# Kernel optimization log

Measured on AMD Instinct MI355X. Metric: run time of the kernel, lower is better.

## Reference

```python
"""Hybrid streaming-encoder residual block (1 layer) with two parallel token mixers merged by
Griffin-style per-channel sigmoid gates.

  h   = x + W_out( sigmoid(gA) * P_A(branch_A) + sigmoid(gB) * P_B(branch_B) ),  branches on RMSNorm(x)
  out = RMSNorm_final(h)

Branch A: chunked gMLP spatial gating unit (128-position blocks, 8 channel groups, chunk-causal
          block-lower-triangular 128x128 position mixing), widened with a SiLU gate path.
Branch B: forgetting attention (FoX), 8 heads x 128, per-frame causal, logits biased by the
          cumulative sum of per-head log forget gates; swept in 128-query blocks; SiLU gate path.

Inputs : x (BATCH, SEQ, D_MODEL) float32 plus learned parameters.
Output : (BATCH, SEQ, D_MODEL).
"""
import math
import jax, jax.numpy as jnp
from jax import lax
import numpy as np

D_MODEL = 1024
BATCH = 8
SEQ = 4096
DEPTH = 1

CHUNK = 64
SGU_BLOCK = 128
Q_BLOCK = 128
E_A = D_MODEL
A_GROUPS = 8
A_GROUP_DIM = E_A // A_GROUPS
FOX_HEADS = 8
FOX_HEAD_DIM = D_MODEL // FOX_HEADS
E_B = FOX_HEADS * FOX_HEAD_DIM
EPS = 1e-6
NEG_INF = -1e30
SPLITS = (E_A, E_A, E_A, E_B, E_B, E_B, E_B, FOX_HEADS, D_MODEL, D_MODEL)
N_IN = sum(SPLITS)


def rmsnorm(x, g):
    xf = x.astype(jnp.float32)
    y = xf * lax.rsqrt(jnp.mean(xf * xf, axis=-1, keepdims=True) + EPS)
    return (y * g.astype(jnp.float32)).astype(x.dtype)


def sgu_branch(u, v, z, ln_g, ln_b, w_s, b_s):
    """Chunked gMLP spatial gating: u * (W_s LN(v) + b) * silu(z).  u, v, z: (B, S, E_A)."""
    B, S, _ = v.shape
    nb = S // SGU_BLOCK
    vg = v.reshape(B, nb, SGU_BLOCK, A_GROUPS, A_GROUP_DIM).astype(jnp.float32)
    mu = jnp.mean(vg, axis=-1, keepdims=True)
    var = jnp.mean(jnp.square(vg - mu), axis=-1, keepdims=True)
    vn = (vg - mu) * lax.rsqrt(var + EPS)
    vn = (vn * ln_g.reshape(A_GROUPS, A_GROUP_DIM) + ln_b.reshape(A_GROUPS, A_GROUP_DIM)).astype(v.dtype)
    pos = jnp.arange(SGU_BLOCK)
    mask = (pos[:, None] // CHUNK) >= (pos[None, :] // CHUNK)
    ws = jnp.where(mask[None], w_s, jnp.zeros_like(w_s))
    y = jnp.einsum('gts,bnsgc->bntgc', ws, vn) + b_s.T[None, None, :, :, None]
    y = y.reshape(B, S, E_A)
    return u * y * jax.nn.silu(z)


def fox_branch(q, k, v, z, f_logit, b_f):
    """Forgetting attention. q,k,v,z: (B, S, E_B); f_logit: (B, S, H)."""
    B, S, _ = q.shape
    to_heads = lambda t: t.reshape(B, S, FOX_HEADS, FOX_HEAD_DIM).transpose(0, 2, 1, 3)
    qh, kh, vh = to_heads(q), to_heads(k), to_heads(v)
    log_f = jax.nn.log_sigmoid((f_logit + b_f).astype(jnp.float32))
    c = jnp.cumsum(log_f.transpose(0, 2, 1), axis=-1)
    scale = 1.0 / math.sqrt(FOX_HEAD_DIM)
    outs = []
    for i in range(S // Q_BLOCK):
        s0 = i * Q_BLOCK
        end = s0 + Q_BLOCK
        qb, kb, vb = qh[:, :, s0:end], kh[:, :, :end], vh[:, :, :end]
        logits = jnp.einsum('bhqd,bhkd->bhqk', qb, kb).astype(jnp.float32) * scale
        logits = logits + c[:, :, s0:end, None] - c[:, :, None, :end]
        mask = (s0 + jnp.arange(Q_BLOCK))[:, None] >= jnp.arange(end)[None, :]
        logits = jnp.where(mask[None, None], logits, NEG_INF)
        p = jax.nn.softmax(logits, axis=-1).astype(vb.dtype)
        outs.append(jnp.einsum('bhqk,bhkd->bhqd', p, vb))
    o = jnp.concatenate(outs, axis=2).transpose(0, 2, 1, 3).reshape(B, S, E_B)
    return o * jax.nn.silu(z)


def setup_inputs(seed: int = 0) -> dict:
    key = jax.random.key(seed)
    ks = jax.random.split(key, 16)
    nrm = lambda k, shape, s: jax.random.normal(k, shape, jnp.float32) * s
    return {
        "x": nrm(ks[0], (BATCH, SEQ, D_MODEL), 1.0),
        "norm1_g": 1.0 + nrm(ks[1], (D_MODEL,), 0.02),
        "w_in": nrm(ks[2], (D_MODEL, N_IN), D_MODEL ** -0.5),
        "sgu_ln_g": 1.0 + nrm(ks[3], (E_A,), 0.02),
        "sgu_ln_b": nrm(ks[4], (E_A,), 0.02),
        "w_spatial": nrm(ks[5], (A_GROUPS, SGU_BLOCK, SGU_BLOCK), SGU_BLOCK ** -0.5),
        "b_spatial": 1.0 + nrm(ks[6], (A_GROUPS, SGU_BLOCK), 0.02),
        "b_forget": 3.0 + nrm(ks[7], (FOX_HEADS,), 0.5),
        "b_gate": nrm(ks[8], (2, D_MODEL), 0.02),
        "w_proj_a": nrm(ks[9], (E_A, D_MODEL), E_A ** -0.5),
        "w_proj_b": nrm(ks[10], (E_B, D_MODEL), E_B ** -0.5),
        "w_out": nrm(ks[11], (D_MODEL, D_MODEL), D_MODEL ** -0.5),
        "norm_f_g": 1.0 + nrm(ks[12], (D_MODEL,), 0.02),
    }


def reference(x, norm1_g, w_in, sgu_ln_g, sgu_ln_b, w_spatial, b_spatial, b_forget,
              b_gate, w_proj_a, w_proj_b, w_out, norm_f_g):
    h = x
    for _ in range(DEPTH):
        xn = rmsnorm(h, norm1_g)
        proj = jnp.einsum('bsd,dn->bsn', xn, w_in)
        idx = list(np.cumsum(SPLITS)[:-1])
        u_a, v_a, z_a, q, k, v, z_b, f_logit, g_a, g_b = jnp.split(proj, idx, axis=-1)
        a = sgu_branch(u_a, v_a, z_a, sgu_ln_g, sgu_ln_b, w_spatial, b_spatial)
        o = fox_branch(q, k, v, z_b, f_logit, b_forget)
        merged = (jax.nn.sigmoid(g_a + b_gate[0]) * jnp.einsum('bse,ed->bsd', a, w_proj_a)
                  + jax.nn.sigmoid(g_b + b_gate[1]) * jnp.einsum('bse,ed->bsd', o, w_proj_b))
        h = h + jnp.einsum('bsd,de->bse', merged, w_out)
    return rmsnorm(h, norm_f_g)
```

## Files before the change

### kernel.hip

```cpp
#include <hip/hip_runtime.h>
#include <hip/hip_cooperative_groups.h>
#include <cstdio>
#include <cstdint>
#include <cmath>
namespace cg = cooperative_groups;
namespace pg8 {
#define PG8_LAS __attribute__((address_space(3)))
typedef unsigned short bf16_t;
typedef short bf16x8 __attribute__((ext_vector_type(8)));
typedef float f32x4 __attribute__((ext_vector_type(4)));
typedef unsigned u32x4 __attribute__((ext_vector_type(4)));
constexpr int BM = 256, BK = 64, HALF = 128, HTB = HALF * BK * 2  , STAGE_BYTES = 8 * HTB, NXCD = 8, WGM = 8;

__host__ __device__ __forceinline__ int lds_byte(int r, int c) { const int st = (r >> 4) * 2 + (c >> 5), rr = r & 15, cc = c & 31, ob = rr * 64 + cc * 2; return st * 1024 + (ob ^ (((ob >> 9) & 1) << 5)); }
__host__ __device__ __forceinline__ void stage_rc(int b, int& R, int& C) { const int st = b / 1024, sb = b % 1024, swz = sb ^ (((sb >> 9) & 1) << 5); R = (st >> 1) * 16 + swz / 64; C = (st & 1) * 32 + (swz % 64) / 2; }
__host__ __device__ __forceinline__ int perm32(int rho) { const int n = rho >> 4, i = rho & 15; return 8 * (i >> 2) + 4 * n + (i & 3); }

struct Unit { int pm, pn; };
struct Gemm { const bf16_t* A; const bf16_t* Bt; int M, N, K; };

struct StaticOrder {
    int nM, nN, nwg, G, c;
    __host__ __device__ void init(int M, int N, int G_, int c_) { nM = M / BM; nN = N / BM; nwg = nM * nN; G = G_; c = c_; }
    __host__ __device__ bool next(int i, Unit& u) const {
// ... 354 lines not shown
        bf16x8 b0 = *reinterpret_cast<const bf16x8*>(a);
        bf16x8 b1 = *reinterpret_cast<const bf16x8*>(a + 32 * 256);
        p0 = __builtin_amdgcn_mfma_f32_32x32x16_bf16(b0, qr[d0], p0, 0, 0, 0);
        p1 = __builtin_amdgcn_mfma_f32_32x32x16_bf16(b1, qr[d0], p1, 0, 0, 0); }
}
template <int VB>
__device__ __forceinline__ void pv_tile(f32x16* o, int vb0, bf16x8 pa0, bf16x8 pa1, bf16x8 pa2, bf16x8 pa3) {
#define TRRD(dst, off) asm volatile("ds_read_b64_tr_b16 %0, %1 offset:%2" : "=&v"(dst) : "v"(vb0), "i"(off) : "memory")
#define VF(l, h) (bf16x8){l[0], l[1], l[2], l[3], h[0], h[1], h[2], h[3]}
#define PV_R(d0, ks, PA, PB) do { s16x4 l0, h0, l1, h1, m0, n0, m1, n1;                                                                \
        constexpr int b_ = VB * SHM_V + v_rd_off(d0, ks, 0), c_ = VB * SHM_V + v_rd_off(d0 + 1, ks, 0);                               \
        TRRD(l0, b_); TRRD(h0, b_ + 2048); TRRD(m0, c_); TRRD(n0, c_ + 2048); TRRD(l1, b_ + 4096); TRRD(h1, b_ + 6144); TRRD(m1, c_ + 4096); TRRD(n1, c_ + 6144); \
        asm volatile("s_waitcnt lgkmcnt(0)" ::: "memory"); SBAR();                                                                   \
        o[d0]     = __builtin_amdgcn_mfma_f32_32x32x16_bf16(PA, VF(l0, h0), o[d0], 0, 0, 0);                                          \
        o[d0 + 1] = __builtin_amdgcn_mfma_f32_32x32x16_bf16(PA, VF(m0, n0), o[d0 + 1], 0, 0, 0);                                      \
        o[d0]     = __builtin_amdgcn_mfma_f32_32x32x16_bf16(PB, VF(l1, h1), o[d0], 0, 0, 0);                                          \
        o[d0 + 1] = __builtin_amdgcn_mfma_f32_32x32x16_bf16(PB, VF(m1, n1), o[d0 + 1], 0, 0, 0); } while (0)
    PV_R(0, 0, pa0, pa1); PV_R(0, 2, pa2, pa3); PV_R(2, 0, pa0, pa1); PV_R(2, 2, pa2, pa3);
#undef PV_R
#undef VF
#undef TRRD
}

struct BlockRef { const bf16* Q; const bf16* K; const bf16* V; bf16* O; const bf16* Z; const float* C; int P0; };
struct Seam { bf16x8 qr[8]; bf16x8 st_v0, st_v1, st_k0, st_k1; };
__device__ __forceinline__ void fill_cb(const float* C, int P0, char* cb) {
    const int n = P0 + QB; const float ref = C[P0];
    for (int i = threadIdx.x * 4; i < n; i += 2048) { const f32x4 c = *(const f32x4*)(C + i); u32x4 o0, o1;
#pragma unroll
        for (int j = 0; j < 4; ++j) { const float x = (ref - c[j]) * INV_SCALE; const unsigned u1 = __float_as_uint(x) & 0xffff0000u; const float r1 = x - __uint_as_float(u1);
            const unsigned u2 = __float_as_uint(r1) & 0xffff0000u; const float r2 = r1 - __uint_as_float(u2); const unsigned u3 = cvtpk(r2, 0.f) & 0xffffu;
            const unsigned w0 = (u1 >> 16) | u2, w1 = u3;
            if (j < 2) { o0[2 * j] = w0; o0[2 * j + 1] = w1; } else { o1[2 * (j - 2)] = w0; o1[2 * (j - 2) + 1] = w1; } }
        *(u32x4*)(cb + (size_t)i * 8) = o0; *(u32x4*)(cb + (size_t)i * 8 + 16) = o1; }
}
#define ROWK(p, k0, rr) ((p) + (size_t)((k0) + (rr)) * KP + sc)
#define VMW() asm volatile("s_waitcnt vmcnt(0)" ::: "memory")
#define VMWN(n) asm volatile("s_waitcnt vmcnt(%0)" :: "i"(n) : "memory")
#define SLOAD_H(Kp, Vp, k0) do { S.st_v0 = load8(ROWK(Vp, k0, sr)); S.st_v1 = load8(ROWK(Vp, k0, 32 + sr));              \
                         S.st_k0 = load8(ROWK(Kp, k0, sr)); S.st_k1 = load8(ROWK(Kp, k0, 32 + sr)); } while (0)
#define OPQ_TID() int t_ = threadIdx.x; asm volatile("" : "+v"(t_)); const int sr_ = t_ >> 4, sc_ = (t_ & 15) * 8
#define SWRITE_HK(bf) do { OPQ_TID(); const int kws_ = KSWZ(sr_, sc_ * 2); *(bf16x8*)(K_lds + (bf) * SHM_K + kws_) = S.st_k0; *(bf16x8*)(K_lds + (bf) * SHM_K + kws_ + 32 * 256) = S.st_k1; } while (0)
#define SWRITE_HV(bf) do { OPQ_TID(); const int vst0_ = v_st(sr_, sc_), vst1_ = v_st(32 + sr_, sc_); *(bf16x8*)(V_lds + (bf) * SHM_V + vst0_) = S.st_v0; *(bf16x8*)(V_lds + (bf) * SHM_V + vst1_) = S.st_v1; } while (0)
#define SWRITE_H(bf) do { SWRITE_HV(bf); SWRITE_HK(bf); } while (0)
__device__ __forceinline__ void fox_prime(const BlockRef& cur, char* lds, char* cbcur, Seam& S) {
    const int tid = threadIdx.x, wid = __builtin_amdgcn_readfirstlane(tid >> 6), lane = tid & 63, r32 = lane & 31, hi = lane >> 5;
    const int sr = tid >> 4, sc = (tid & 15) * 8; char* K_lds = lds + 2 * SHM_V;
    for (int d0 = 0; d0 < 8; ++d0) S.qr[d0] = load8(cur.Q + (size_t)(wid * QBLK + r32) * QP + d0 * 16 + hi * 8);
    SLOAD_H(cur.K, cur.V, cur.P0 + QB - KVBLK); VMW(); SWRITE_HK(0);
    fill_cb(cur.C, cur.P0, cbcur);
    __syncthreads();
}
__device__ __forceinline__ void fox_block(const BlockRef& cur, const BlockRef& nxt, char* lds, char* cbcur, char* cbnxt, Seam& S) {
    const int tid = threadIdx.x, wid = __builtin_amdgcn_readfirstlane(tid >> 6), lane = tid & 63, r32 = lane & 31, hi = lane >> 5;
    const int W = 1 << 30;
    const int NT = (cur.P0 + QB) / KVBLK;
    const int qlo = cur.P0 + wid * QBLK, qm = qlo + r32 - 4 * hi;
    char* V_lds = lds; char* K_lds = lds + 2 * SHM_V;
    float* ws = (float*)(lds + LDS_WS_OFF) + wid * 64; float* li_l = ws, * al_l = ws + 32;
    float m_reg = -1e30f, l_reg = 0; f32x16 o[4] = {};
    const int sr = tid >> 4, sc = (tid & 15) * 8;
    const int vb0 = (int)(uintptr_t)V_lds + v_rd_base(lane);
    const bf16* Kh = cur.K; const bf16* Vh = cur.V;
    const char* cbl = cbcur + 8 * r32;
#define RESC(a) do { if (__any((a) < 1.f)) { if (hi == 0) al_l[r32] = (a); asm volatile("s_waitcnt lgkmcnt(0)" ::: "memory");              \
                     for (int d_ = 0; d_ < 4; ++d_) for (int r = 0; r < 16; ++r) o[d_][r] *= al_l[crow(r, hi)]; } } while (0)
#define KBASE(t) ((NT - 1 - (t)) * KVBLK)
#define MASKT(P0_, P1_, t) do { const int kb_ = KBASE(t); if (kb_ + KVBLK - 1 > qlo) mask_tile(P0_, P1_, qm - kb_, (unsigned)W); } while (0)
    constexpr int NQL = 8;
#define SEAM_K0() do { VMWN(NQL); SWRITE_HK(0); SBAR(); } while (0)
    f32x16 pA0, pA1, pB0, pB1; float mnA, mnB, alA, alB; bf16x8 pa0, pa1, pa2, pa3;
    SWRITE_HV(0); SBAR();
    if (NT > 1) { SLOAD_H(Kh, Vh, KBASE(1)); }
    SBAR(); qkt<0>(pA0, pA1, K_lds, cbl + 8 * KBASE(0), r32, hi, S.qr);
    MASKT(pA0, pA1, 0); partialSM(pA0, pA1, m_reg, mnA, alA);
    if (NT > 1) { VMW(); SWRITE_H(1); }
    __syncthreads();
#define HALF_STEP(PX0, PX1, mnX, alX, PY0, PY1, alY, t, KB, VB, SB) do {                                                      \
        SBAR(); if ((t) + 1 < NT) { SLOAD_H(Kh, Vh, KBASE((t) + 1)); SBAR(); }     \
        qkt<KB>(PX0, PX1, K_lds, cbl + 8 * KBASE(t), r32, hi, S.qr);                                             \
        finishSM(PY0, PY1, alY, l_reg, pa0, pa1, pa2, pa3); SBAR();                                                           \
        pv_tile<VB>(o, vb0, pa0, pa1, pa2, pa3); MASKT(PX0, PX1, (t)); partialSM(PX0, PX1, m_reg, mnX, alX);                                        \
        __syncthreads();                                                                                                      \
        if ((t) + 1 < NT) { VMW(); SWRITE_H(SB); }                                                                          \
        RESC(alX); __syncthreads(); } while (0)
    for (int t = 1; t + 1 < NT; t += 2) {
        HALF_STEP(pB0, pB1, mnB, alB, pA0, pA1, alA, t, 1, 0, 0);
        HALF_STEP(pA0, pA1, mnA, alA, pB0, pB1, alB, t + 1, 0, 1, 1);
    }
    const bool even = (NT & 1) == 0;
    if (even) { SBAR(); qkt<1>(pB0, pB1, K_lds, cbl + 8 * KBASE(NT - 1), r32, hi, S.qr); SBAR(); }
    SLOAD_H(nxt.K, nxt.V, nxt.P0 + QB - KVBLK); SBAR();
#pragma unroll
    for (int d0 = 0; d0 < 8; ++d0) S.qr[d0] = load8(nxt.Q + (size_t)(wid * QBLK + r32) * QP + d0 * 16 + hi * 8);
    SBAR();
    finishSM(pA0, pA1, alA, l_reg, pa0, pa1, pa2, pa3); SBAR();
    pv_tile<0>(o, vb0, pa0, pa1, pa2, pa3);
    if (even) { MASKT(pB0, pB1, NT - 1); partialSM(pB0, pB1, m_reg, mnB, alB); __syncthreads(); RESC(alB);
        finishSM(pB0, pB1, alB, l_reg, pa0, pa1, pa2, pa3); SBAR(); pv_tile<1>(o, vb0, pa0, pa1, pa2, pa3); }
    SBAR(); SEAM_K0();
    if (hi == 0) li_l[r32] = l_reg; asm volatile("s_waitcnt lgkmcnt(0)" ::: "memory");
    float rli[16];
#pragma unroll
    for (int r = 0; r < 16; ++r) rli[r] = __builtin_amdgcn_rcpf(li_l[crow(r, hi)]);
    {
        int ln = lane; asm volatile("" : "+v"(ln)); const int r32e = ln & 31, hie = ln >> 5;
        char* stg = lds + LDS_STG_OFF + wid * 4352;
        bf16* Ow = cur.O + (size_t)(wid * QBLK) * QP; const bf16* Zw = cur.Z + (size_t)(wid * QBLK) * ZP;
#pragma unroll
        for (int half = 0; half < 2; ++half) {
#pragma unroll
            for (int rr = 0; rr < 8; ++rr) { const int r = half * 8 + rr; const int lrow = (rr & 3) + 8 * (rr >> 2) + 4 * hie;
#pragma unroll
                for (int d0 = 0; d0 < 4; ++d0) *(unsigned short*)(stg + lrow * 272 + (d0 * 32 + r32e) * 2) = (unsigned short)cvtpk(o[d0][r] * rli[r], 0.f); }
            asm volatile("s_waitcnt lgkmcnt(0)" ::: "memory");
#pragma unroll
            for (int it = 0; it < 4; ++it) { const int lrow = it * 4 + (ln >> 4), ch = ln & 15, grow = half * 16 + lrow;
                const u32x4 ov = *(const u32x4*)(stg + lrow * 272 + ch * 16); const u32x4 z = *(const u32x4*)(Zw + (size_t)grow * ZP + ch * 8);
                u32x4 w;
                w.x = cvtpk(__uint_as_float(ov.x << 16) * __uint_as_float(z.x << 16), __uint_as_float(ov.x & 0xffff0000u) * __uint_as_float(z.x & 0xffff0000u));
                w.y = cvtpk(__uint_as_float(ov.y << 16) * __uint_as_float(z.y << 16), __uint_as_float(ov.y & 0xffff0000u) * __uint_as_float(z.y & 0xffff0000u));
                w.z = cvtpk(__uint_as_float(ov.z << 16) * __uint_as_float(z.z << 16), __uint_as_float(ov.z & 0xffff0000u) * __uint_as_float(z.z & 0xffff0000u));
                w.w = cvtpk(__uint_as_float(ov.w << 16) * __uint_as_float(z.w << 16), __uint_as_float(ov.w & 0xffff0000u) * __uint_as_float(z.w & 0xffff0000u));
                *(u32x4*)(Ow + (size_t)grow * QP + ch * 8) = w; }
            asm volatile("s_waitcnt lgkmcnt(0)" ::: "memory");
        }
    }
    fill_cb(nxt.C, nxt.P0, cbnxt);
    __syncthreads();
#undef RESC
#undef KBASE
#undef MASKT
#undef SEAM_K0
#undef HALF_STEP
}
#undef ROWK
#undef VMW
#undef VMWN
#undef SLOAD_H
#undef SWRITE_HK
#undef SWRITE_HV
#undef SWRITE_H
#undef OPQ_TID
#undef KSWZ
#undef SBAR

struct Tensors { const bf16* AO; const bf16* K; const bf16* V; const bf16* ZB; const float* C; };
__device__ __forceinline__ BlockRef make_ref(const Tensors& T, int bh, int qb) {
    const int b = bh >> 3, h = bh & 7; const size_t row0 = (size_t)b * SEQ + (size_t)qb * QB;
    BlockRef r;
    r.Q = T.AO + row0 * QP + 1024 + h * D; r.O = (bf16*)r.Q;
    r.K = T.K + (size_t)b * SEQ * KP + h * D; r.V = T.V + (size_t)b * SEQ * KP + h * D;
    r.Z = T.ZB + row0 * ZP + h * D; r.C = T.C + (size_t)bh * SEQ; r.P0 = qb * QB;
    return r;
}
__device__ __forceinline__ void fox_phase(char* lds, const Tensors& T, int vcu, int G) {
    constexpr int total = 64 * 8;
    int L = vcu; if (L >= total) return;
    int pass = 0, par = 0;
    char* cb0 = lds + LDS_CB_OFF;
    BlockRef cur = make_ref(T, L >> 3, L & 7);
    Seam S;
    fox_prime(cur, lds, cb0, S);
    for (;;) {
        const bool more_pass = pass == 0, more_item = L + G < total, last = !more_pass && !more_item;
        int passn = pass + 1, Ln = L;
        if (!more_pass) { passn = 0; Ln = more_item ? L + G : L; }
        const int qbn = passn ? 15 - (Ln & 7) : (Ln & 7);
        const BlockRef nxt = last ? cur : make_ref(T, Ln >> 3, qbn);
        fox_block(cur, nxt, lds, cb0, cb0, S);
        if (last) break;
        cur = nxt; pass = passn; L = Ln; par ^= 1;
    }
}
}

#ifndef MK_N_LAUNCHES
#define MK_N_LAUNCHES 1
#endif
constexpr int N_LAUNCHES = MK_N_LAUNCHES;
constexpr int N_PHASES = 7;
constexpr int NWAVES = 8;
constexpr int BATCH = 8, SEQ = 4096, DM = 1024, T = BATCH * SEQ, NIN = 9224, NH = 8;
constexpr int NP1 = 7168, NG = 2048;
constexpr float EPS = 1e-6f;
constexpr size_t MiB = 1u << 20;
constexpr size_t WS_SSQ = 0, WS_LOGF = 1 * MiB, WS_CC = 2 * MiB, WS_WSM = 3 * MiB;
constexpr size_t WS_W1 = 4 * MiB, WS_WG = 18 * MiB, WS_WAB = 22 * MiB, WS_WO = 26 * MiB;
constexpr size_t WS_AO = 32 * MiB, WS_VA = 160 * MiB, WS_ZA = 224 * MiB, WS_K = 288 * MiB, WS_V = 352 * MiB, WS_ZB = 416 * MiB, WS_END = 480 * MiB;
constexpr int RING_BYTES = 131072, LDS_BYTES = 147456;
static_assert(fa::LDS_BYTES <= LDS_BYTES, "attention LDS");

#define GAS __attribute__((address_space(1)))
#define LAS __attribute__((address_space(3)))
typedef unsigned short bf16;
typedef unsigned v4u __attribute__((ext_vector_type(4)));
typedef float f32x4 __attribute__((ext_vector_type(4)));
typedef short bf16x8 __attribute__((ext_vector_type(8)));
#define LDS_WAIT() asm volatile("s_waitcnt lgkmcnt(0)" ::: "memory")
__device__ __forceinline__ unsigned f2bf(float f) { unsigned u = __builtin_bit_cast(unsigned, f); return (u + 0x7fffu + ((u >> 16) & 1u)) >> 16; }
__device__ __forceinline__ unsigned pk2(float lo, float hi) { return pg8::cvt_pk_bf16_c(lo, hi); }
__device__ __forceinline__ float wave_sum(float v) {
#pragma unroll
    for (int o = 1; o < 64; o <<= 1) v += __shfl_xor(v, o);
    return v;
}
__device__ __forceinline__ void transpose_item(const float* W, int ldw, int nblk, bf16* WT, int ldt, LAS float* scr, int item, int lane) {
    const int kb = item / nblk, nb = item % nblk, k0 = 64 * kb, n0 = 32 * nb;
#pragma unroll 8
    for (int i = 0; i < 32; ++i) { const int kk = 2 * i + (lane >> 5); scr[kk * 33 + (lane & 31)] = W[(size_t)(k0 + kk) * ldw + n0 + (lane & 31)]; }
    LDS_WAIT(); asm volatile("" ::: "memory");
    const int c = lane & 7;
#pragma unroll
    for (int j = 0; j < 4; ++j) { const int n = (lane >> 3) + 8 * j; const LAS float* s = scr + (8 * c) * 33 + n;
        v4u o; o.x = pk2(s[0 * 33], s[1 * 33]); o.y = pk2(s[2 * 33], s[3 * 33]); o.z = pk2(s[4 * 33], s[5 * 33]); o.w = pk2(s[6 * 33], s[7 * 33]);
        *(GAS v4u*)(WT + (size_t)(n0 + n) * ldt + k0 + 8 * c) = o; }
    LDS_WAIT(); asm volatile("" ::: "memory");
}

#define XB_TMO      128
#define XB_XCNT(j)  (256  + 64 * (j))
#define XB_XSUB(j)  (1280 + 64 * (j))
#define XB_XGEN(j)  (2304 + 64 * (j))
#define XB_TOP      3328
#define XB_TOPGEN   3392
#define XCD_BAR_WORDS 3456
#define XB_SPIN_CAP (1u << 18)

__device__ __forceinline__ unsigned xb_ld(unsigned* p)              { return __hip_atomic_load(p, __ATOMIC_RELAXED, __HIP_MEMORY_SCOPE_AGENT); }
__device__ __forceinline__ unsigned xb_add(unsigned* p, unsigned v) { return __hip_atomic_fetch_add(p, v, __ATOMIC_RELAXED, __HIP_MEMORY_SCOPE_AGENT); }
__device__ __forceinline__ unsigned xb_xcc_id() { return (unsigned)__builtin_amdgcn_s_getreg((3 << 11) | 20) & 0xFu; }
#define XB_SPIN(cond, bar) do { unsigned _sp = 0; while (cond) { __builtin_amdgcn_s_sleep(1); \
    if ((++_sp & 255u) == 0u) { if (xb_ld(&(bar)[XB_TMO])) break; if (_sp > XB_SPIN_CAP) { atomicAdd(&(bar)[XB_TMO], 1u); break; } } } } while (0)

struct XcdBarrier {
    unsigned* bar; unsigned x;
    volatile LAS unsigned* st;
};

__device__ __forceinline__ XcdBarrier xcd_barrier_post(unsigned* bar, volatile LAS unsigned* st) {
    XcdBarrier b; b.bar = bar; b.x = xb_xcc_id(); b.st = st;
    if (threadIdx.x == 0) (void)xb_add(&bar[XB_XCNT(b.x)], 1u);
    return b;
}
__device__ __forceinline__ void xcd_barrier_complete(unsigned* bar, unsigned x, unsigned& nloc, unsigned& nx) {
    const unsigned G = gridDim.x * gridDim.y * gridDim.z;
    unsigned sum, cnt, mine, sp = 0u;
    for (;;) {
        sum = 0u; cnt = 0u; mine = 0u;
#pragma unroll
        for (unsigned j = 0; j < 16; ++j) { const unsigned c = xb_ld(&bar[XB_XCNT(j)]); sum += c; cnt += (c > 0u) ? 1u : 0u; mine = (j == x) ? c : mine; }
        if (sum == G) break;
        __builtin_amdgcn_s_sleep(1);
        if ((++sp & 255u) == 0u) { if (xb_ld(&bar[XB_TMO])) break; if (sp > XB_SPIN_CAP) { atomicAdd(&bar[XB_TMO], 1u); break; } }
    }
    nloc = mine > 0u ? mine : 1u; nx = cnt > 0u ? cnt : 1u;
}

__device__ __forceinline__ void xcd_barrier(const XcdBarrier& b) {
    asm volatile("s_waitcnt vmcnt(0)" ::: "memory");
    __syncthreads();
    if (threadIdx.x == 0) {
        unsigned* bar = b.bar;
        __builtin_amdgcn_s_waitcnt(0);
        unsigned nloc = b.st[0], nx = b.st[1];
        if (nloc == 0u) { xcd_barrier_complete(bar, b.x, nloc, nx); b.st[0] = nloc; b.st[1] = nx; }
        const unsigned old = xb_add(&bar[XB_XSUB(b.x)], 1u);
        const unsigned gen = old / nloc;
        if (old + 1u == (gen + 1u) * nloc) {
            __builtin_amdgcn_fence(__ATOMIC_RELEASE, "agent");
            asm volatile("s_waitcnt vmcnt(0)" ::: "memory");
            const unsigned og = xb_add(&bar[XB_TOP], 1u);
            const unsigned tg = og / nx;
            if (og + 1u == (tg + 1u) * nx) xb_add(&bar[XB_TOPGEN], 1u);
            else XB_SPIN(xb_ld(&bar[XB_TOPGEN]) == tg, bar);
            __builtin_amdgcn_fence(__ATOMIC_ACQUIRE, "agent");
            xb_add(&bar[XB_XGEN(b.x)], 1u);
            asm volatile("s_waitcnt vmcnt(0)" ::: "memory");
        } else {
            XB_SPIN(xb_ld(&bar[XB_XGEN(b.x)]) == gen, bar);
            __builtin_amdgcn_fence(__ATOMIC_ACQUIRE, "agent");
            asm volatile("s_waitcnt vmcnt(0)" ::: "memory");
        }
    }
    __syncthreads();
}

constexpr size_t WS_BAR = 512 * 1024, WS_CNT = WS_BAR + 16384; constexpr int BAR_BYTES = 16384 + 128 * 256, MISC_OFF = 147200;
static_assert(XCD_BAR_WORDS * 4 <= 16384 && fa::LDS_BYTES <= MISC_OFF, "barrier words / LDS map");
struct Args { const float* in[13]; float* out; unsigned char* ws; int ph_lo, ph_hi; };

__device__ __forceinline__ void p0_prologue(const Args& a, LAS unsigned char* lds, int vcu, int G, int tid, int lane, int wave) {
    unsigned char* ws = a.ws;
    const float* x = a.in[0]; const float* n1g = a.in[1]; const float* w_in = a.in[2]; const float* w_sp = a.in[5]; const float* b_f = a.in[7];
    const float* wpa = a.in[9]; const float* wpb = a.in[10]; const float* wout = a.in[11];
    bf16* W1t = (bf16*)(ws + WS_W1); bf16* WGt = (bf16*)(ws + WS_WG); bf16* WABt = (bf16*)(ws + WS_WAB); bf16* WOt = (bf16*)(ws + WS_WO);
    bf16* WSM = (bf16*)(ws + WS_WSM); float* ssq = (float*)(ws + WS_SSQ); float* logf_ = (float*)(ws + WS_LOGF);
    bf16* XN = (bf16*)a.out;
    const int gw = vcu * NWAVES + wave, NGW = G * NWAVES, gt = vcu * 512 + tid, NGT = G * 512;
    LAS float* wf = (LAS float*)(lds + 73728);
    for (int i = tid; i < 8192; i += 512) { const int k = i >> 3, h = i & 7; wf[h * 1024 + k] = w_in[(size_t)k * NIN + 7168 + h]; }
    LAS float* scr = (LAS float*)(lds + wave * 8448);
    constexpr int I1 = 16 * (NP1 / 32), IG = 16 * (NG / 32), IS = 16 * 32;
    constexpr int NITEMS = I1 + IG + 3 * IS;
    for (int it = gw; it < NITEMS; it += NGW) {
        int r = it;
        if (r < I1) { transpose_item(w_in, NIN, NP1 / 32, W1t, 1024, scr, r, lane); continue; } r -= I1;
        if (r < IG) { transpose_item(w_in + 7176, NIN, NG / 32, WGt, 1024, scr, r, lane); continue; } r -= IG;
        if (r < IS) { transpose_item(wpa, 1024, 32, WABt, 2048, scr, r, lane); continue; } r -= IS;
        if (r < IS) { transpose_item(wpb, 1024, 32, WABt + 1024, 2048, scr, r, lane); continue; } r -= IS;
        transpose_item(wout, 1024, 32, WOt, 1024, scr, r, lane);
    }
    for (int i = gt; i < 8 * 128 * 128; i += NGT) { const int s = i & 127, t = (i >> 7) & 127; const float v = ((t >> 6) >= (s >> 6)) ? w_sp[i] : 0.f; WSM[i] = (bf16)f2bf(v); }
    for (int i = gt; i < T; i += NGT) ssq[i] = 0.f;
    __syncthreads();
    const GAS f32x4* gp = (const GAS f32x4*)n1g + lane;
    f32x4 gv[4];
#pragma unroll
    for (int j = 0; j < 4; ++j) gv[j] = gp[64 * j];
    f32x4 nv[4];
    const int RPW = (T + NGW - 1) / NGW, mbeg = gw * RPW, mend = (mbeg + RPW < T) ? mbeg + RPW : T;
    if (mbeg < mend) { const GAS f32x4* xr0 = (const GAS f32x4*)(x + (size_t)mbeg * DM) + lane;
#pragma unroll
        for (int j = 0; j < 4; ++j) nv[j] = xr0[64 * j]; }
    for (int m = mbeg; m < mend; ++m) {
        f32x4 v[4]; float s2 = 0.f;
#pragma unroll
        for (int j = 0; j < 4; ++j) { v[j] = nv[j]; s2 += (v[j].x * v[j].x + v[j].y * v[j].y) + (v[j].z * v[j].z + v[j].w * v[j].w); }
        if (m + 1 < mend) { const GAS f32x4* xr = (const GAS f32x4*)(x + (size_t)(m + 1) * DM) + lane;
#pragma unroll
            for (int j = 0; j < 4; ++j) nv[j] = xr[64 * j]; }
        const float rstd = 1.0f / sqrtf(wave_sum(s2) * (1.f / DM) + EPS);
#pragma unroll
        for (int j = 0; j < 4; ++j) v[j] = v[j] * rstd * gv[j];
        GAS unsigned long long* o8 = (GAS unsigned long long*)(XN + (size_t)m * DM) + lane;
#pragma unroll
        for (int j = 0; j < 4; ++j) o8[64 * j] = (unsigned long long)pk2(v[j].x, v[j].y) | ((unsigned long long)pk2(v[j].z, v[j].w) << 32);
        float f[8];
#pragma unroll
        for (int h = 0; h < 8; ++h) { float acc = 0.f;
#pragma unroll
            for (int j = 0; j < 4; ++j) { const f32x4 w = *(const LAS f32x4*)(wf + h * 1024 + 256 * j + 4 * lane); acc += (v[j].x * w.x + v[j].y * w.y) + (v[j].z * w.z + v[j].w * w.w); }
            f[h] = acc; }
        float q4[4], q2[2], fz;
        { const bool b = (lane & 1) != 0;
#pragma unroll
          for (int k = 0; k < 4; ++k) { const float keep = b ? f[2 * k + 1] : f[2 * k], give = b ? f[2 * k] : f[2 * k + 1]; q4[k] = keep + __shfl_xor(give, 1); } }
        { const bool b = (lane & 2) != 0;
#pragma unroll
          for (int k = 0; k < 2; ++k) { const float keep = b ? q4[2 * k + 1] : q4[2 * k], give = b ? q4[2 * k] : q4[2 * k + 1]; q2[k] = keep + __shfl_xor(give, 2); } }
        { const bool b = (lane & 4) != 0; const float keep = b ? q2[1] : q2[0], give = b ? q2[0] : q2[1]; fz = keep + __shfl_xor(give, 4); }
        fz += __shfl_xor(fz, 8); fz += __shfl_xor(fz, 16); fz += __shfl_xor(fz, 32);
        if (lane < 8) { const float z = fz + b_f[lane]; const float ls = fminf(z, 0.f) - log1pf(expf(-fabsf(z)));
            const int b = m >> 12, s = m & 4095; logf_[((size_t)(b * NH + lane) << 12) + s] = ls; }
    }
}
__device__ __forceinline__ void cumsum_bh(const float* logf_, float* cc, int bh, LAS unsigned char* lds, int tid, int lane, int wave) {
    LAS float* wt = (LAS float*)lds;
    const float* src = logf_ + (size_t)bh * SEQ + tid * 8; float* dst = cc + (size_t)bh * SEQ + tid * 8;
    f32x4 a = *(const f32x4*)src, b = *(const f32x4*)(src + 4);
    a.y += a.x; a.z += a.y; a.w += a.z; b.x += a.w; b.y += b.x; b.z += b.y; b.w += b.z;
    float tot = b.w, inc = tot;
#pragma unroll
    for (int o = 1; o < 64; o <<= 1) { const float n = __shfl_up(inc, o); if (lane >= o) inc += n; }
    if (lane == 63) wt[wave] = inc;
    __syncthreads();
    float base = inc - tot;
    for (int w = 0; w < wave; ++w) base += wt[w];
    a = a + base; b = b + base;
    *(f32x4*)dst = a; *(f32x4*)(dst + 4) = b;
    __syncthreads();
}
constexpr int VN_PITCH = 260, YT_PITCH = 528, YT_OFF = 128 * VN_PITCH;
__device__ __forceinline__ void sgu_item(LAS unsigned char* lds, const bf16* VA, bf16* AO, const bf16* ZA, const bf16* WSM, const float* ln_g, const float* ln_b, const float* b_sp,
                                         int rb, int g, int tid, int lane, int wave, v4u (&vin)[4], int rbn, int gn, bool has_next) {
    const int r0 = rb * 128;
    v4u ureg[4], zreg[4];
    {
        const int row = tid >> 2, q = tid & 3;
        const v4u* up0 = (const v4u*)(AO + (size_t)(r0 + row) * 2048 + g * 128 + q * 32);
        const v4u* zp0 = (const v4u*)(ZA + (size_t)(r0 + row) * 1024 + g * 128 + q * 32);
#pragma unroll
        for (int i = 0; i < 4; ++i) { ureg[i] = up0[i]; zreg[i] = zp0[i]; }
    }
    {
        const int row = tid >> 2, q = tid & 3;
        float v[32];
#pragma unroll
        for (int i = 0; i < 4; ++i) { const v4u w = vin[i];
            v[8 * i + 0] = __uint_as_float(w.x << 16); v[8 * i + 1] = __uint_as_float(w.x & 0xffff0000u); v[8 * i + 2] = __uint_as_float(w.y << 16); v[8 * i + 3] = __uint_as_float(w.y & 0xffff0000u);
            v[8 * i + 4] = __uint_as_float(w.z << 16); v[8 * i + 5] = __uint_as_float(w.z & 0xffff0000u); v[8 * i + 6] = __uint_as_float(w.w << 16); v[8 * i + 7] = __uint_as_float(w.w & 0xffff0000u); }
        float s = 0.f;
#pragma unroll
        for (int i = 0; i < 32; ++i) s += v[i];
        s += __shfl_xor(s, 1); s += __shfl_xor(s, 2);
        const float mu = s * (1.f / 128.f); float s2 = 0.f;
#pragma unroll
        for (int i = 0; i < 32; ++i) { v[i] -= mu; s2 += v[i] * v[i]; }
        s2 += __shfl_xor(s2, 1); s2 += __shfl_xor(s2, 2);
        const float rstd = 1.0f / sqrtf(s2 * (1.f / 128.f) + EPS);
        const f32x4* gp = (const f32x4*)(ln_g + g * 128 + q * 32); const f32x4* bp = (const f32x4*)(ln_b + g * 128 + q * 32);
        LAS unsigned* dst = (LAS unsigned*)(lds + row * VN_PITCH + q * 64);
#pragma unroll
        for (int i = 0; i < 8; ++i) { const f32x4 gg = gp[i], bb = bp[i];
            dst[2 * i] = pk2(v[4 * i] * rstd * gg.x + bb.x, v[4 * i + 1] * rstd * gg.y + bb.y);
            dst[2 * i + 1] = pk2(v[4 * i + 2] * rstd * gg.z + bb.z, v[4 * i + 3] * rstd * gg.w + bb.w); }
    }
    __syncthreads();
    if (has_next) {
        const int row = tid >> 2, q = tid & 3;
        const v4u* vp = (const v4u*)(VA + (size_t)(rbn * 128 + row) * 1024 + gn * 128 + q * 32);
#pragma unroll
        for (int i = 0; i < 4; ++i) vin[i] = vp[i];
    }
    {
        const int fr = lane & 15, fq = lane >> 4, c = 16 * wave + fr;
        bf16x8 X[4];
#pragma unroll
        for (int kb = 0; kb < 4; ++kb) {
            const LAS unsigned short* p = (const LAS unsigned short*)(lds + (32 * kb + 8 * fq) * VN_PITCH + c * 2);
#pragma unroll
            for (int j = 0; j < 8; ++j) X[kb][j] = (short)p[j * (VN_PITCH / 2)];
        }
        const bf16* wg = WSM + (size_t)g * 16384 + fr * 128 + 8 * fq;
        f32x4 acc[8];
#pragma unroll
        for (int m = 0; m < 8; ++m) { acc[m] = (f32x4){0.f, 0.f, 0.f, 0.f};
#pragma unroll
            for (int kb = 0; kb < 4; ++kb) { if (m < 4 && kb >= 2) continue;
                const bf16x8 Y = *(const bf16x8*)(wg + m * 2048 + kb * 32);
                acc[m] = __builtin_amdgcn_mfma_f32_16x16x32_bf16(X[kb], Y, acc[m], 0, 0, 0); } }
#pragma unroll
        for (int m = 0; m < 8; ++m) { const int t = 16 * m + fr; const float bs = b_sp[g * 128 + t];
            *(LAS f32x4*)(lds + YT_OFF + t * YT_PITCH + (16 * wave + 4 * fq) * 4) = acc[m] + bs; }
    }
    __syncthreads();
    {
        const int row = tid >> 2, q = tid & 3;
        v4u* up = (v4u*)(AO + (size_t)(r0 + row) * 2048 + g * 128 + q * 32);
        const LAS f32x4* yp = (const LAS f32x4*)(lds + YT_OFF + row * YT_PITCH + q * 128);
#pragma unroll
        for (int i = 0; i < 4; ++i) { const v4u u = ureg[i], z = zreg[i]; const f32x4 y0 = yp[2 * i], y1 = yp[2 * i + 1];
            v4u o;
            o.x = pk2(__uint_as_float(u.x << 16) * y0.x * __uint_as_float(z.x << 16), __uint_as_float(u.x & 0xffff0000u) * y0.y * __uint_as_float(z.x & 0xffff0000u));
            o.y = pk2(__uint_as_float(u.y << 16) * y0.z * __uint_as_float(z.y << 16), __uint_as_float(u.y & 0xffff0000u) * y0.w * __uint_as_float(z.y & 0xffff0000u));
            o.z = pk2(__uint_as_float(u.z << 16) * y1.x * __uint_as_float(z.z << 16), __uint_as_float(u.z & 0xffff0000u) * y1.y * __uint_as_float(z.z & 0xffff0000u));
            o.w = pk2(__uint_as_float(u.w << 16) * y1.z * __uint_as_float(z.w << 16), __uint_as_float(u.w & 0xffff0000u) * y1.w * __uint_as_float(z.w & 0xffff0000u));
            up[i] = o; }
    }
}


__global__ void __launch_bounds__(NWAVES * 64, 2) fwd_mega(Args args) {
    extern __shared__ __attribute__((aligned(16))) unsigned char lds_raw[];
    LAS unsigned char* lds = (LAS unsigned char*)lds_raw;
    __builtin_assume(__builtin_amdgcn_workitem_id_y() == 0); __builtin_assume(__builtin_amdgcn_workitem_id_z() == 0);
    const int wave = __builtin_amdgcn_readfirstlane(threadIdx.x >> 6);
#define PH_IDS() int tid = threadIdx.x; asm volatile("" : "+v"(tid)); const int lane = tid & 63
    const int G = gridDim.x; const int bx = blockIdx.x; const int vcu = (G % 8 == 0) ? (bx % 8) * (G / 8) + bx / 8 : bx;
    unsigned char* ws = args.ws;
    const int lo = args.ph_lo, hi = args.ph_hi;
#define IN(k) (lo <= (k) && (k) < hi)
#define SEAM(k) do { if (IN(k) && IN((k) + 1)) { if ((k) == 0) cg::this_grid().sync(); else xcd_barrier(xbar); } } while (0)
    { volatile LAS unsigned* m_ = (volatile LAS unsigned*)(lds + MISC_OFF); if (threadIdx.x < 16) m_[threadIdx.x] = 0u; }
    __syncthreads();
    if (lo == 0 && blockIdx.x == 0) { unsigned* bz = (unsigned*)(ws + WS_BAR); for (int i = threadIdx.x; i < BAR_BYTES / 4; i += NWAVES * 64) bz[i] = 0u; }
    XcdBarrier xbar; xbar.bar = (unsigned*)(ws + WS_BAR); xbar.x = 0; xbar.st = (volatile LAS unsigned*)(lds + MISC_OFF);
    bf16* XN = (bf16*)args.out;
    bf16* AO = (bf16*)(ws + WS_AO); bf16* VA = (bf16*)(ws + WS_VA); bf16* ZA = (bf16*)(ws + WS_ZA); bf16* KB = (bf16*)(ws + WS_K); bf16* VB = (bf16*)(ws + WS_V); bf16* ZB = (bf16*)(ws + WS_ZB);
    bf16* GA = VA; bf16* GB = ZA; bf16* MG = KB;
    float* ssq = (float*)(ws + WS_SSQ); float* logf_ = (float*)(ws + WS_LOGF); float* cc = (float*)(ws + WS_CC);

    if (IN(0)) { PH_IDS(); p0_prologue(args, lds, vcu, G, tid, lane, wave); __syncthreads(); }
    SEAM(0);
    xbar = xcd_barrier_post((unsigned*)(ws + WS_BAR), (volatile LAS unsigned*)(lds + MISC_OFF));
    if (IN(1)) {
        { PH_IDS(); for (int bh = vcu; bh < BATCH * NH; bh += G) cumsum_bh(logf_, cc, bh, lds, tid, lane, wave); }
        pg8::Gemm g{XN, (const bf16*)(ws + WS_W1), T, NP1, DM}; pg8::StaticOrder S; S.init(T, NP1, G, bx);
        pg8::EpiP1 E{AO, VA, ZA, KB, VB, ZB};
        pg8::gemm_phase<pg8::EpiP1, pg8::StaticOrder, true, true>(lds, g, S, E);
    }
    SEAM(1);
    if (IN(2)) {
        const bf16* WSM = (const bf16*)(ws + WS_WSM);
        const fa::Tensors FT{AO, KB, VB, ZB, cc};
        if (vcu & 1) { fa::fox_phase((char*)lds_raw, FT, vcu, G); __syncthreads(); { PH_IDS(); v4u vin[4];
                if (vcu < 2048) { const v4u* vp = (const v4u*)(VA + (size_t)((vcu >> 3) * 128 + (tid >> 2)) * 1024 + (vcu & 7) * 128 + (tid & 3) * 32);
#pragma unroll
                    for (int i = 0; i < 4; ++i) vin[i] = vp[i]; }
                for (int it = vcu; it < 2048; it += G) { const int itn = it + G; sgu_item(lds, VA, AO, ZA, WSM, args.in[3], args.in[4], args.in[6], it >> 3, it & 7, tid, lane, wave, vin, itn >> 3, itn & 7, itn < 2048); } } }
        else { { PH_IDS(); v4u vin[4];
                if (vcu < 2048) { const v4u* vp = (const v4u*)(VA + (size_t)((vcu >> 3) * 128 + (tid >> 2)) * 1024 + (vcu & 7) * 128 + (tid & 3) * 32);
#pragma unroll
                    for (int i = 0; i < 4; ++i) vin[i] = vp[i]; }
                for (int it = vcu; it < 2048; it += G) { const int itn = it + G; sgu_item(lds, VA, AO, ZA, WSM, args.in[3], args.in[4], args.in[6], it >> 3, it & 7, tid, lane, wave, vin, itn >> 3, itn & 7, itn < 2048); } } __syncthreads(); fa::fox_phase((char*)lds_raw, FT, vcu, G); }
    }
    SEAM(2);
    if (IN(3)) {
        pg8::Gemm g{XN, (const bf16*)(ws + WS_WG), T, NG, DM}; pg8::StaticOrder S; S.init(T, NG, G, bx);
        pg8::EpiGate E{GA, GB, args.in[8]};
        pg8::gemm_phase<pg8::EpiGate, pg8::StaticOrder, true, true>(lds, g, S, E);
    }
    if (G != 256) SEAM(3);
    if (IN(4)) {
        pg8::Gemm g{AO, (const bf16*)(ws + WS_WAB), T, DM, 2 * DM}; pg8::StaticOrder S; S.init(T, DM, G, bx);
        pg8::EpiMerged E{GA, GB, MG};
        pg8::gemm_phase<pg8::EpiMerged, pg8::StaticOrder, true, true>(lds, g, S, E);
    }
    SEAM(4);
    if (IN(5)) {
        pg8::Gemm g{MG, (const bf16*)(ws + WS_WO), T, DM, DM}; pg8::StaticOrder S; S.init(T, DM, G, bx);
        if (N_LAUNCHES == 1) { pg8::EpiOutNorm E{args.in[0], args.out, ssq, (unsigned*)(ws + WS_CNT), args.in[12], EPS};
            pg8::gemm_phase<pg8::EpiOutNorm, pg8::StaticOrder, true, true>(lds, g, S, E); }
        else { pg8::EpiOut E{args.in[0], args.out, ssq};
            pg8::gemm_phase<pg8::EpiOut, pg8::StaticOrder, true, true>(lds, g, S, E); }
    }
    if (N_LAUNCHES != 1) SEAM(5);
    if (IN(6) && N_LAUNCHES != 1) {
        PH_IDS(); const float* nfg = args.in[12];
        const int gw = vcu * NWAVES + wave, NGW = G * NWAVES;
        const GAS f32x4* gp = (const GAS f32x4*)nfg + lane;
        f32x4 gv[4];
#pragma unroll
        for (int j = 0; j < 4; ++j) gv[j] = gp[64 * j];
        for (int m = gw; m < T; m += NGW) {
            GAS f32x4* hr = (GAS f32x4*)(args.out + (size_t)m * DM) + lane;
            const float rstd = 1.0f / sqrtf(ssq[m] * (1.f / DM) + EPS);
#pragma unroll
            for (int j = 0; j < 4; ++j) { const f32x4 h = hr[64 * j]; hr[64 * j] = h * rstd * gv[j]; }
        }
    }
#undef IN
#undef SEAM
}


extern "C" void kernel_launch(void* const* d_in, const int* in_sizes, int n_in, void* d_out, int out_size, void* d_ws, size_t ws_size, hipStream_t stream) {
    static int grid = 0;
    if (grid == 0) {
        if (n_in != 13 || in_sizes[0] != T * DM || out_size != T * DM || ws_size < WS_END) { fprintf(stderr, "kernel_launch: shape/workspace mismatch (n_in %d, in0 %d, out %d, ws %zu)\n", n_in, n_in > 0 ? in_sizes[0] : -1, out_size, ws_size); grid = -1; return; }
        int dev = 0, cus = 0, per_cu = 0;
        if (hipGetDevice(&dev) != hipSuccess || hipDeviceGetAttribute(&cus, hipDeviceAttributeMultiprocessorCount, dev) != hipSuccess) { grid = -1; return; }
        if (hipFuncSetAttribute((const void*)fwd_mega, hipFuncAttributeMaxDynamicSharedMemorySize, LDS_BYTES) != hipSuccess) { fprintf(stderr, "kernel_launch: hipFuncSetAttribute failed\n"); grid = -1; return; }
        if (hipOccupancyMaxActiveBlocksPerMultiprocessor(&per_cu, (const void*)fwd_mega, NWAVES * 64, LDS_BYTES) != hipSuccess || per_cu < 1) { fprintf(stderr, "kernel_launch: occupancy query says %d\n", per_cu); per_cu = 1; }
        (void)hipGetLastError();
        grid = cus;
    }
    if (grid < 0) return;
    Args a{};
    for (int i = 0; i < 13; ++i) a.in[i] = (const float*)d_in[i];
    a.out = (float*)d_out; a.ws = (unsigned char*)d_ws;
    if (N_LAUNCHES == 1) {
        a.ph_lo = 0; a.ph_hi = N_PHASES;
        void* kargs[] = {&a};
        hipError_t e = hipLaunchCooperativeKernel((const void*)fwd_mega, dim3(grid), dim3(NWAVES * 64), kargs, LDS_BYTES, stream);
        if (e != hipSuccess) fprintf(stderr, "kernel_launch: cooperative launch failed: %s (grid %d)\n", hipGetErrorString(e), grid);
    } else {
        for (int p = 0; p < N_PHASES; ++p) { a.ph_lo = p; a.ph_hi = p + 1; hipLaunchKernelGGL(fwd_mega, dim3(grid), dim3(NWAVES * 64), LDS_BYTES, stream, a); }
    }
}
```

Before: 1.328 ms.

## Defer non-critical weight transposes into phase 2 and interleave prologue rows

The prologue now only transposes the first-GEMM weights; the gate, projection and output weight transposes move into phase 2, run after the SGU items on each workgroup, and overlap with the attention work before the later GEMMs need them. Prologue rows are assigned round-robin across waves instead of contiguous blocks. The forget-gate reduction replaces the butterfly transpose-reduce with eight full wave sums, which costs more shuffles per row but is simpler. This shortens the serial prologue before the grid barrier, at the cost of extra work inside phase 2's critical path.

```diff
diff --git a/kernel.hip b/kernel.hip
--- a/kernel.hip
+++ b/kernel.hip
@@ -680,15 +680,8 @@
     for (int i = tid; i < 8192; i += 512) { const int k = i >> 3, h = i & 7; wf[h * 1024 + k] = w_in[(size_t)k * NIN + 7168 + h]; }
     LAS float* scr = (LAS float*)(lds + wave * 8448);
     constexpr int I1 = 16 * (NP1 / 32), IG = 16 * (NG / 32), IS = 16 * 32;
-    constexpr int NITEMS = I1 + IG + 3 * IS;
-    for (int it = gw; it < NITEMS; it += NGW) {
-        int r = it;
-        if (r < I1) { transpose_item(w_in, NIN, NP1 / 32, W1t, 1024, scr, r, lane); continue; } r -= I1;
-        if (r < IG) { transpose_item(w_in + 7176, NIN, NG / 32, WGt, 1024, scr, r, lane); continue; } r -= IG;
-        if (r < IS) { transpose_item(wpa, 1024, 32, WABt, 2048, scr, r, lane); continue; } r -= IS;
-        if (r < IS) { transpose_item(wpb, 1024, 32, WABt + 1024, 2048, scr, r, lane); continue; } r -= IS;
-        transpose_item(wout, 1024, 32, WOt, 1024, scr, r, lane);
-    }
+    for (int it = gw; it < I1; it += NGW) transpose_item(w_in, NIN, NP1 / 32, W1t, 1024, scr, it, lane);
+    (void)IG; (void)IS; (void)WGt; (void)WABt; (void)WOt; (void)wpa; (void)wpb; (void)wout;
     for (int i = gt; i < 8 * 128 * 128; i += NGT) { const int s = i & 127, t = (i >> 7) & 127; const float v = ((t >> 6) >= (s >> 6)) ? w_sp[i] : 0.f; WSM[i] = (bf16)f2bf(v); }
     for (int i = gt; i < T; i += NGT) ssq[i] = 0.f;
     __syncthreads();
@@ -697,15 +690,14 @@
 #pragma unroll
     for (int j = 0; j < 4; ++j) gv[j] = gp[64 * j];
     f32x4 nv[4];
-    const int RPW = (T + NGW - 1) / NGW, mbeg = gw * RPW, mend = (mbeg + RPW < T) ? mbeg + RPW : T;
-    if (mbeg < mend) { const GAS f32x4* xr0 = (const GAS f32x4*)(x + (size_t)mbeg * DM) + lane;
+    if (gw < T) { const GAS f32x4* xr0 = (const GAS f32x4*)(x + (size_t)gw * DM) + lane;
 #pragma unroll
         for (int j = 0; j < 4; ++j) nv[j] = xr0[64 * j]; }
-    for (int m = mbeg; m < mend; ++m) {
+    for (int m = gw; m < T; m += NGW) {
         f32x4 v[4]; float s2 = 0.f;
 #pragma unroll
         for (int j = 0; j < 4; ++j) { v[j] = nv[j]; s2 += (v[j].x * v[j].x + v[j].y * v[j].y) + (v[j].z * v[j].z + v[j].w * v[j].w); }
-        if (m + 1 < mend) { const GAS f32x4* xr = (const GAS f32x4*)(x + (size_t)(m + 1) * DM) + lane;
+        if (m + NGW < T) { const GAS f32x4* xr = (const GAS f32x4*)(x + (size_t)(m + NGW) * DM) + lane;
 #pragma unroll
             for (int j = 0; j < 4; ++j) nv[j] = xr[64 * j]; }
         const float rstd = 1.0f / sqrtf(wave_sum(s2) * (1.f / DM) + EPS);
@@ -719,16 +711,10 @@
         for (int h = 0; h < 8; ++h) { float acc = 0.f;
 #pragma unroll
             for (int j = 0; j < 4; ++j) { const f32x4 w = *(const LAS f32x4*)(wf + h * 1024 + 256 * j + 4 * lane); acc += (v[j].x * w.x + v[j].y * w.y) + (v[j].z * w.z + v[j].w * w.w); }
-            f[h] = acc; }
-        float q4[4], q2[2], fz;
-        { const bool b = (lane & 1) != 0;
-#pragma unroll
-          for (int k = 0; k < 4; ++k) { const float keep = b ? f[2 * k + 1] : f[2 * k], give = b ? f[2 * k] : f[2 * k + 1]; q4[k] = keep + __shfl_xor(give, 1); } }
-        { const bool b = (lane & 2) != 0;
-#pragma unroll
-          for (int k = 0; k < 2; ++k) { const float keep = b ? q4[2 * k + 1] : q4[2 * k], give = b ? q4[2 * k] : q4[2 * k + 1]; q2[k] = keep + __shfl_xor(give, 2); } }
-        { const bool b = (lane & 4) != 0; const float keep = b ? q2[1] : q2[0], give = b ? q2[0] : q2[1]; fz = keep + __shfl_xor(give, 4); }
-        fz += __shfl_xor(fz, 8); fz += __shfl_xor(fz, 16); fz += __shfl_xor(fz, 32);
+            f[h] = wave_sum(acc); }
+        float fz = f[0];
+#pragma unroll
+        for (int h = 1; h < 8; ++h) fz = (lane == h) ? f[h] : fz;
         if (lane < 8) { const float z = fz + b_f[lane]; const float ls = fminf(z, 0.f) - log1pf(expf(-fabsf(z)));
             const int b = m >> 12, s = m & 4095; logf_[((size_t)(b * NH + lane) << 12) + s] = ls; }
     }
@@ -828,6 +814,21 @@
     }
 }
 
+
+__device__ __forceinline__ void late_transposes(const Args& a, LAS unsigned char* lds, int vcu, int G, int lane, int wave) {
+    unsigned char* ws = a.ws; const float* w_in = a.in[2]; const float* wpa = a.in[9]; const float* wpb = a.in[10]; const float* wout = a.in[11];
+    bf16* WGt = (bf16*)(ws + WS_WG); bf16* WABt = (bf16*)(ws + WS_WAB); bf16* WOt = (bf16*)(ws + WS_WO);
+    LAS float* scr = (LAS float*)(lds + wave * 8448);
+    constexpr int IG = 16 * (NG / 32), IS = 16 * 32;
+    const int gw = vcu * NWAVES + wave, NGW = G * NWAVES;
+    for (int it = gw; it < IG + 3 * IS; it += NGW) {
+        int r = it;
+        if (r < IG) { transpose_item(w_in + 7176, NIN, NG / 32, WGt, 1024, scr, r, lane); continue; } r -= IG;
+        if (r < IS) { transpose_item(wpa, 1024, 32, WABt, 2048, scr, r, lane); continue; } r -= IS;
+        if (r < IS) { transpose_item(wpb, 1024, 32, WABt + 1024, 2048, scr, r, lane); continue; } r -= IS;
+        transpose_item(wout, 1024, 32, WOt, 1024, scr, r, lane);
+    }
+}
 
 __global__ void __launch_bounds__(NWAVES * 64, 2) fwd_mega(Args args) {
     extern __shared__ __attribute__((aligned(16))) unsigned char lds_raw[];
@@ -866,12 +867,12 @@
                 if (vcu < 2048) { const v4u* vp = (const v4u*)(VA + (size_t)((vcu >> 3) * 128 + (tid >> 2)) * 1024 + (vcu & 7) * 128 + (tid & 3) * 32);
 #pragma unroll
                     for (int i = 0; i < 4; ++i) vin[i] = vp[i]; }
-                for (int it = vcu; it < 2048; it += G) { const int itn = it + G; sgu_item(lds, VA, AO, ZA, WSM, args.in[3], args.in[4], args.in[6], it >> 3, it & 7, tid, lane, wave, vin, itn >> 3, itn & 7, itn < 2048); } } }
+                for (int it = vcu; it < 2048; it += G) { const int itn = it + G; sgu_item(lds, VA, AO, ZA, WSM, args.in[3], args.in[4], args.in[6], it >> 3, it & 7, tid, lane, wave, vin, itn >> 3, itn & 7, itn < 2048); } __syncthreads(); late_transposes(args, lds, vcu, G, lane, wave); } }
         else { { PH_IDS(); v4u vin[4];
                 if (vcu < 2048) { const v4u* vp = (const v4u*)(VA + (size_t)((vcu >> 3) * 128 + (tid >> 2)) * 1024 + (vcu & 7) * 128 + (tid & 3) * 32);
 #pragma unroll
                     for (int i = 0; i < 4; ++i) vin[i] = vp[i]; }
-                for (int it = vcu; it < 2048; it += G) { const int itn = it + G; sgu_item(lds, VA, AO, ZA, WSM, args.in[3], args.in[4], args.in[6], it >> 3, it & 7, tid, lane, wave, vin, itn >> 3, itn & 7, itn < 2048); } } __syncthreads(); fa::fox_phase((char*)lds_raw, FT, vcu, G); }
+                for (int it = vcu; it < 2048; it += G) { const int itn = it + G; sgu_item(lds, VA, AO, ZA, WSM, args.in[3], args.in[4], args.in[6], it >> 3, it & 7, tid, lane, wave, vin, itn >> 3, itn & 7, itn < 2048); } __syncthreads(); late_transposes(args, lds, vcu, G, lane, wave); } __syncthreads(); fa::fox_phase((char*)lds_raw, FT, vcu, G); }
     }
     SEAM(2);
     if (IN(3)) {
```

Measured after the change: 1.328 ms. No clear change (-0.0%).
